# Kernel optimization log

Hardware: AMD Instinct MI355X
Metric: run time of the kernel (lower is better)

Reference implementation:

```python
"""Hybrid diffusion / flow-matching backbone, one inference step (4 interleaved layers).

Layer i uses token mixer (i mod 2): even layers = multi-scale pooling mixer (PoolFormer style),
odd layers = bidirectional retention in chunkwise-recurrent form (RetNet style). Every layer is
followed by a squared-ReLU MLP. Each sub-layer is pre-RMSNorm with adaLN shift/scale/gate taken
from SiLU(cond) through a per-layer linear map (cond = c for latent tokens, c_ctx for context tokens).
Context tokens are an un-noised prefix of the same trunk: they read only context tokens; latent
retention scans start from the final context states of their own direction; pooling treats the
context and the latent as separate sequences.

Inputs:
  x_prompt  (BATCH, SEQ, D_MODEL)          context tokens of new requests (group i)
  x_sample  (DEC_BATCH, DEC_SEQ, D_MODEL)  noisy latent tokens, flattened GRID_W-wide grid (group ii)
  state_ret (DEC_BATCH, N_RET_LAYERS, 2, RET_HEADS, RET_DK, RET_DV)  cached final context retention
            states per retention layer, direction axis = (forward, backward), for PAST_LEN context tokens
  c         (DEC_BATCH, D_MODEL)           conditioning vectors of the denoising requests
  c_ctx     (D_MODEL,)                     learned constant conditioning of context tokens
  ... weights.
Output tuple:
  (y_prompt  (BATCH, SEQ, D_MODEL),
   y_sample  (DEC_BATCH, DEC_SEQ, D_MODEL),
   new_state_ret (BATCH, N_RET_LAYERS, 2, RET_HEADS, RET_DK, RET_DV))
"""
import jax, jax.numpy as jnp
from jax import lax

D_MODEL = 1024
BATCH = 16
SEQ = 256
DEPTH = 4
DEC_BATCH = 2
DEC_SEQ = 4096

GRID_W = 64
N_MIXERS = 2
N_POOL_LAYERS = (DEPTH + 1) // 2
N_RET_LAYERS = DEPTH // 2
POOL_WINDOWS = (2, 4, 8, 16)
POOL_GROUPS = 4
POOL_GC = D_MODEL // POOL_GROUPS
RET_HEADS = 4
RET_DK = D_MODEL // RET_HEADS
RET_DV = 2 * RET_DK
RET_HK = RET_HEADS * RET_DK
RET_HV = RET_HEADS * RET_DV
RET_IN = 2 * RET_HK + 2 * RET_HV
RET_CHUNK = 128
D_FF = 4 * D_MODEL
ROPE_BASE = 10000.0
NORM_EPS = 1e-6
GN_EPS = 1e-5
N_MOD = 6


def rmsnorm(x, w):
    xf = x.astype(jnp.float32)
    y = xf * lax.rsqrt(jnp.mean(jnp.square(xf), axis=-1, keepdims=True) + NORM_EPS)
    return (y * w.astype(jnp.float32)).astype(x.dtype)


def pool_mean_1d(x, w, axis):
    """Centred window mean of width w along `axis` (offsets [-w//2, w - w//2 - 1]), clipped at the
    boundary and divided by the number of valid positions; cumulative-sum form. Returns float32."""
    L = x.shape[axis]
    cs = jnp.cumsum(x.astype(jnp.float32), axis=axis)
    cs = jnp.pad(cs, [(1, 0) if a == axis else (0, 0) for a in range(x.ndim)])
    t = jnp.arange(L)
    lo = jnp.clip(t - w // 2, 0, L)
    hi = jnp.clip(t - w // 2 + w, 0, L)
    s = jnp.take(cs, hi, axis=axis) - jnp.take(cs, lo, axis=axis)
    cnt_shape = [L if a == axis else 1 for a in range(x.ndim)]
    cnt = (hi - lo).astype(jnp.float32).reshape(cnt_shape)
    return s / cnt


def pool_mixer(h, pw, pb, ps, grid):
    """Multi-scale pooling mixer: group g takes (mean over window POOL_WINDOWS[g]) - token, then a
    per-group linear map, then a per-channel scale. Latent tokens pool over a centred w x w grid
    window; context tokens pool over a centred 1-D window."""
    B, L, _ = h.shape
    outs = []
    for g, w in enumerate(POOL_WINDOWS):
        xg = h[..., g * POOL_GC:(g + 1) * POOL_GC]
        if grid:
            rows = L // GRID_W
            xr = xg.reshape(B, rows, GRID_W, POOL_GC)
            m = pool_mean_1d(pool_mean_1d(xr, w, 1), w, 2).reshape(B, L, POOL_GC)
        else:
            m = pool_mean_1d(xg, w, 1)
        d = (m - xg.astype(jnp.float32)).astype(h.dtype)
        outs.append(d @ pw[g] + pb[g])
    return jnp.concatenate(outs, axis=-1) * ps


def rope_2d(x):
    """Axial 2-D rotary on (B, H, L, DK): first half of DK rotated by grid row, second by column."""
    L = x.shape[2]
    t = jnp.arange(L)
    row = (t // GRID_W).astype(jnp.float32)
    col = (t % GRID_W).astype(jnp.float32)
    half = RET_DK // 2
    quarter = half // 2
    freqs = ROPE_BASE ** (-jnp.arange(quarter, dtype=jnp.float32) / quarter)

    def rot(xa, pos):
        ang = pos[:, None] * freqs[None, :]
        cos = jnp.cos(ang).astype(x.dtype)
        sin = jnp.sin(ang).astype(x.dtype)
        x1, x2 = xa[..., :quarter], xa[..., quarter:]
        return jnp.concatenate([x1 * cos - x2 * sin, x2 * cos + x1 * sin], axis=-1)

    return jnp.concatenate([rot(x[..., :half], row), rot(x[..., half:], col)], axis=-1)


def retention_chunked(q, k, v, log_gamma, s0, strict):
    """Chunkwise-recurrent retention. q,k (B,H,L,DK), v (B,H,L,DV), log_gamma (H,), s0 (B,H,DK,DV).
    S_n = gamma S_{n-1} + k_n^T v_n ; o_n = q_n S_n (strict=True excludes the diagonal term).
    Returns o (B,H,L,DV) float32 and the final state (B,H,DK,DV) float32."""
    b, h, L, _ = q.shape
    dv = v.shape[-1]
    n = L // RET_CHUNK

    def to_chunks(a):
        return jnp.moveaxis(a.astype(jnp.float32).reshape(b, h, n, RET_CHUNK, a.shape[-1]), 2, 0)

    qc, kc, vc = to_chunks(q), to_chunks(k), to_chunks(v)
    idx = jnp.arange(RET_CHUNK, dtype=jnp.float32)
    diff = idx[:, None] - idx[None, :]
    mask = (diff > 0) if strict else (diff >= 0)
    lg = log_gamma.astype(jnp.float32)
    dmat = jnp.where(mask[None], jnp.exp(lg[:, None, None] * jnp.maximum(diff, 0.0)[None]), 0.0)
    xi = jnp.exp(lg[:, None] * (idx + 1.0)[None])[:, :, None]
    zeta = jnp.exp(lg[:, None] * (RET_CHUNK - 1.0 - idx)[None])[:, :, None]
    g_chunk = jnp.exp(lg * RET_CHUNK)[:, None, None]

    def step(S, inp):
        qb, kb, vb = inp
        scores = jnp.einsum('bhid,bhjd->bhij', qb, kb) * dmat
        o = jnp.einsum('bhij,bhje->bhie', scores, vb) + jnp.einsum('bhid,bhde->bhie', qb * xi, S)
        S = g_chunk * S + jnp.einsum('bhjd,bhje->bhde', kb * zeta, vb)
        return S, o

    s_fin, oc = lax.scan(step, s0.astype(jnp.float32), (qc, kc, vc))
    o = jnp.moveaxis(oc, 0, 2).reshape(b, h, L, dv)
    return o, s_fin


def retention_mixer(h, w_in, decay_exp, gn_w, w_out, s0_f, s0_b, grid):
    """Bidirectional multi-scale retention: forward scan (with diagonal) + backward scan (strict),
    separate per-direction decays, per-head GroupNorm, swish output gate, output projection."""
    B, L, _ = h.shape
    proj = h @ w_in
    q, k, v, g = jnp.split(proj, [RET_HK, 2 * RET_HK, 2 * RET_HK + RET_HV], axis=-1)

    def heads(a, d):
        return a.reshape(B, L, RET_HEADS, d).transpose(0, 2, 1, 3)

    q = heads(q, RET_DK)
    k = heads(k, RET_DK) * (RET_DK ** -0.5)
    v = heads(v, RET_DV)
    if grid:
        q = rope_2d(q)
        k = rope_2d(k)
    lg = jnp.log1p(-jnp.exp2(-decay_exp.astype(jnp.float32)))
    o_f, s_f = retention_chunked(q, k, v, lg[0], s0_f, False)
    o_b, s_b = retention_chunked(q[:, :, ::-1], k[:, :, ::-1], v[:, :, ::-1], lg[1], s0_b, True)
    o = o_f + o_b[:, :, ::-1]
    mu = jnp.mean(o, axis=-1, keepdims=True)
    var = jnp.mean(jnp.square(o - mu), axis=-1, keepdims=True)
    o = (o - mu) * lax.rsqrt(var + GN_EPS) * gn_w.astype(jnp.float32)[:, None, :]
    o = o.transpose(0, 2, 1, 3).reshape(B, L, RET_HV).astype(h.dtype)
    out = (jax.nn.silu(g) * o) @ w_out
    return out, s_f, s_b


def sq_relu_mlp(h, w1, w2):
    return jnp.square(jax.nn.relu(h @ w1)) @ w2


def trunk(x, cond, state_ret, grid, w_ada, b_ada, norm_mix_w, norm_mlp_w, pool_w, pool_b,
          pool_scale, ret_w_in, ret_decay, ret_gn_w, ret_w_out, mlp_w1, mlp_w2, final_norm_w):
    """Runs DEPTH layers. cond (B or 1, D). state_ret None => context path (zero initial scan
    states, returns stacked final states); otherwise latent path starting from cached states."""
    B = x.shape[0]
    new_states = []
    for i in range(DEPTH):
        j = i // N_MIXERS
        mod = (jax.nn.silu(cond) @ w_ada[i] + b_ada[i])[:, None, :]
        sh_a, sc_a, g_a, sh_m, sc_m, g_m = jnp.split(mod, N_MOD, axis=-1)
        h = rmsnorm(x, norm_mix_w[i]) * (1 + sc_a) + sh_a
        if i % N_MIXERS == 0:
            mix = pool_mixer(h, pool_w[j], pool_b[j], pool_scale[j], grid)
        else:
            if state_ret is None:
                s0 = jnp.zeros((B, RET_HEADS, RET_DK, RET_DV), jnp.float32)
                s0_f, s0_b = s0, s0
            else:
                s0_f, s0_b = state_ret[:, j, 0], state_ret[:, j, 1]
            mix, s_f, s_b = retention_mixer(h, ret_w_in[j], ret_decay[j], ret_gn_w[j], ret_w_out[j],
                                            s0_f, s0_b, grid)
            if state_ret is None:
                new_states.append(jnp.stack([s_f, s_b], axis=1))
        x = x + g_a * mix
        h = rmsnorm(x, norm_mlp_w[i]) * (1 + sc_m) + sh_m
        x = x + g_m * sq_relu_mlp(h, mlp_w1[i], mlp_w2[i])
    y = rmsnorm(x, final_norm_w)
    if state_ret is None:
        return y, jnp.stack(new_states, axis=1)
    return y, None


def setup_inputs(seed: int = 0) -> dict:
    key = jax.random.key(seed)
    ks = jax.random.split(key, 20)
    f32 = jnp.float32
    nrm = lambda k, s: jax.random.normal(k, s, f32)
    return {
        "x_prompt": nrm(ks[0], (BATCH, SEQ, D_MODEL)),
        "x_sample": nrm(ks[1], (DEC_BATCH, DEC_SEQ, D_MODEL)),
        "state_ret": 0.5 * nrm(ks[2], (DEC_BATCH, N_RET_LAYERS, 2, RET_HEADS, RET_DK, RET_DV)),
        "c": nrm(ks[3], (DEC_BATCH, D_MODEL)),
        "c_ctx": nrm(ks[4], (D_MODEL,)),
        "w_ada": 0.5 * D_MODEL ** -0.5 * nrm(ks[5], (DEPTH, D_MODEL, N_MOD * D_MODEL)),
        "b_ada": 0.01 * nrm(ks[6], (DEPTH, N_MOD * D_MODEL)),
        "norm_mix_w": 1.0 + 0.05 * nrm(ks[7], (DEPTH, D_MODEL)),
        "norm_mlp_w": 1.0 + 0.05 * nrm(ks[8], (DEPTH, D_MODEL)),
        "pool_w": POOL_GC ** -0.5 * nrm(ks[9], (N_POOL_LAYERS, POOL_GROUPS, POOL_GC, POOL_GC)),
        "pool_b": 0.01 * nrm(ks[10], (N_POOL_LAYERS, POOL_GROUPS, POOL_GC)),
        "pool_scale": 1.0 + 0.1 * nrm(ks[11], (N_POOL_LAYERS, D_MODEL)),
        "ret_w_in": D_MODEL ** -0.5 * nrm(ks[12], (N_RET_LAYERS, D_MODEL, RET_IN)),
        "ret_decay": 5.0 + jnp.arange(RET_HEADS, dtype=f32)[None, None, :]
                     + 0.1 * nrm(ks[13], (N_RET_LAYERS, 2, RET_HEADS)),
        "ret_gn_w": 1.0 + 0.05 * nrm(ks[14], (N_RET_LAYERS, RET_HEADS, RET_DV)),
        "ret_w_out": RET_HV ** -0.5 * nrm(ks[15], (N_RET_LAYERS, RET_HV, D_MODEL)),
        "mlp_w1": D_MODEL ** -0.5 * nrm(ks[16], (DEPTH, D_MODEL, D_FF)),
        "mlp_w2": D_FF ** -0.5 * nrm(ks[17], (DEPTH, D_FF, D_MODEL)),
        "final_norm_w": 1.0 + 0.05 * nrm(ks[18], (D_MODEL,)),
    }


def reference(x_prompt, x_sample, state_ret, c, c_ctx, w_ada, b_ada, norm_mix_w, norm_mlp_w,
              pool_w, pool_b, pool_scale, ret_w_in, ret_decay, ret_gn_w, ret_w_out, mlp_w1,
              mlp_w2, final_norm_w):
    y_prompt, new_state_ret = trunk(x_prompt, c_ctx[None, :], None, False, w_ada, b_ada,
                                    norm_mix_w, norm_mlp_w, pool_w, pool_b, pool_scale, ret_w_in,
                                    ret_decay, ret_gn_w, ret_w_out, mlp_w1, mlp_w2, final_norm_w)
    y_sample, _ = trunk(x_sample, c, state_ret, True, w_ada, b_ada, norm_mix_w, norm_mlp_w,
                        pool_w, pool_b, pool_scale, ret_w_in, ret_decay, ret_gn_w, ret_w_out,
                        mlp_w1, mlp_w2, final_norm_w)
    return (y_prompt, y_sample, new_state_ret)
```

## Files before the change

### kernel.hip

```cpp
#include <hip/hip_runtime.h>
#include <hip/hip_cooperative_groups.h>
#include <cstdio>
#include <cstdint>
namespace cg = cooperative_groups;

#define LAS __attribute__((address_space(3)))
typedef unsigned short bf16_t;
typedef short bf16x8 __attribute__((ext_vector_type(8)));
typedef float f32x4 __attribute__((ext_vector_type(4)));
typedef float f32x2 __attribute__((ext_vector_type(2)));
typedef unsigned u32x4 __attribute__((ext_vector_type(4)));
typedef unsigned u32x2 __attribute__((ext_vector_type(2)));

constexpr int D = 1024, FF = 4096, T_CTX = 4096, T = 12288, RIN = 6144, HV = 2048, NMOD = 6144;
constexpr float NORM_EPS = 1e-6f, GN_EPS = 1e-5f;
constexpr int NWAVES = 8, NTHREADS = 512;
constexpr size_t MiB = 1u << 20;
constexpr size_t WS_W1T = 0, WS_W2T = 32 * MiB, WS_WINT = 64 * MiB, WS_WOUTT = 88 * MiB, WS_PWT = 96 * MiB, WS_MODP = 97 * MiB, WS_MOD = 102 * MiB,
                 WS_TAB = 103 * MiB, WS_X = 104 * MiB, WS_HB = 152 * MiB, WS_Q = 176 * MiB, WS_K = 200 * MiB, WS_V = 224 * MiB, WS_G = 272 * MiB,
                 WS_O = 320 * MiB, WS_VT = 416 * MiB, WS_SBUF = 464 * MiB, WS_END = 624 * MiB;
constexpr size_t WS_KT = WS_O + 48 * MiB  , WS_DBUF = WS_G, WS_A = WS_O, WS_HF32 = WS_O, WS_VS = WS_O + 48 * MiB, WS_H = WS_SBUF;
constexpr size_t WS_BAR = WS_MOD + 512 * 1024;
constexpr size_t WS_ROWSS = WS_TAB + 128 * 1024;
constexpr size_t WS_BIASP = WS_VS, WS_BIASU = WS_MOD + 528 * 1024, WS_BIASI = WS_BIASU + 4 * 3 * 4096 * 4;
// ... 91 lines not shown
        const int row0 = u.pm * BM + wr * 64 + fr, col0 = u.pn * BM + wc * 32 + 8 * fq;
        const int cv = u.pm < 16 ? 0 : (u.pm < 32 ? 1 : 2);
#pragma unroll
        for (int bj = 0; bj < 2; ++bj)
#pragma unroll
            for (int n = 0; n < 2; ++n) {
                const int co = col0 + bj * HALF + 4 * n;
                const f32x4 gv = *(const f32x4*)(gate + cv * 6144 + co);
#pragma unroll
                for (int ai = 0; ai < 2; ++ai)
#pragma unroll
                    for (int m = 0; m < 4; ++m) { f32x4* px = (f32x4*)(X + (size_t)(row0 + ai * HALF + m * 16) * 1024 + co); f32x4 xv = *px; xv = xv + gv * acc[ai][bj][m][n]; *px = xv; } }
    }
};
struct EpiRes192 {
    static constexpr bool PERM = false, AFTER_DRAIN = false;
    float* X; int nh; bf16_t* HB; float* rowss; const PG8_LAS float* tab; mutable int ord;
    __device__ __forceinline__ void operator()(const f32x4 (&acc)[2][2][3][2], const Unit& u, int wr, int wc, int fr, int fq) const {
        const int row0 = u.pm * 192 + wr * 48 + fr, col0 = u.pn * BM + wc * 32 + 8 * fq;
        const PG8_LAS float* tb = tab + ord * 1536 + wc * 32 + 8 * fq; ++ord;
        float ss[2][3];
#pragma unroll
        for (int ai = 0; ai < 2; ++ai)
#pragma unroll
            for (int m = 0; m < 3; ++m) ss[ai][m] = 0.f;
#pragma unroll
        for (int bj = 0; bj < 2; ++bj) {
            f32x4 xin[2][2][3];
#pragma unroll
            for (int n = 0; n < 2; ++n)
#pragma unroll
                for (int ai = 0; ai < 2; ++ai)
#pragma unroll
                    for (int m = 0; m < 3; ++m) xin[n][ai][m] = *(const f32x4*)(X + (size_t)(row0 + ai * 96 + m * 16) * 1024 + col0 + bj * HALF + 4 * n);
#pragma unroll
            for (int n = 0; n < 2; ++n) {
                const int co = col0 + bj * HALF + 4 * n, cl = bj * HALF + 4 * n;
                const f32x4 g0 = *(const PG8_LAS f32x4*)(tb + cl), g1 = *(const PG8_LAS f32x4*)(tb + 256 + cl), g2 = *(const PG8_LAS f32x4*)(tb + 512 + cl);
                const f32x4 w0 = *(const PG8_LAS f32x4*)(tb + 768 + cl), w1 = *(const PG8_LAS f32x4*)(tb + 1024 + cl), w2 = *(const PG8_LAS f32x4*)(tb + 1280 + cl);
#pragma unroll
                for (int ai = 0; ai < 2; ++ai)
#pragma unroll
                    for (int m = 0; m < 3; ++m) { const int row = row0 + ai * 96 + m * 16; const f32x4 gv = row < 4096 ? g0 : (row < 8192 ? g1 : g2);
                        f32x4 xv = xin[n][ai][m]; xv = xv + gv * acc[ai][bj][m][n]; *(f32x4*)(X + (size_t)row * 1024 + co) = xv;
                        if (nh) { const f32x4 wv = row < 4096 ? w0 : (row < 8192 ? w1 : w2); const f32x4 y = xv * wv;
                            ss[ai][m] += (xv[0] * xv[0] + xv[1] * xv[1]) + (xv[2] * xv[2] + xv[3] * xv[3]);
                            u32x2 o; o.x = cvt_pk_bf16(y[0], y[1]); o.y = cvt_pk_bf16(y[2], y[3]); *(u32x2*)(HB + (size_t)row * 1024 + co) = o; } } } }
        if (nh) {
#pragma unroll
            for (int ai = 0; ai < 2; ++ai)
#pragma unroll
                for (int m = 0; m < 3; ++m) { float v = ss[ai][m]; v += __shfl_xor(v, 16); v += __shfl_xor(v, 32);
                    if (fq == 0) rowss[(size_t)(row0 + ai * 96 + m * 16) * 16 + u.pn * 4 + wc] = v; } }
    }
};
struct EpiFinal192 {
    static constexpr bool PERM = false, AFTER_DRAIN = true;
    const float* X; float* out; const float* fnw; const PG8_LAS float* tab; unsigned* gstat; unsigned* gflag;
    __device__ __forceinline__ void operator()(const f32x4 (&)[2][2][3][2], const Unit&, int, int, int, int) const {}
    __device__ __forceinline__ void fused(const f32x4 (&acc)[2][2][3][2], const Unit& u, int wr, int wc, int fr, int fq, PG8_LAS unsigned char* lds, int wid, int lane) const {
        const int row0 = u.pm * 192 + wr * 48 + fr, col0 = u.pn * BM + wc * 32 + 8 * fq;
        const PG8_LAS float* tb = tab + wc * 32 + 8 * fq;
        PG8_LAS float* red = (PG8_LAS float*)lds;
        PG8_LAS float* rsl = (PG8_LAS float*)(lds + 4096);
        const int tid = wid * 64 + lane;
        f32x4 xv[2][2][2][3]; float ss[2][3];
#pragma unroll
        for (int ai = 0; ai < 2; ++ai)
#pragma unroll
            for (int m = 0; m < 3; ++m) ss[ai][m] = 0.f;
#pragma unroll
        for (int bj = 0; bj < 2; ++bj) {
#pragma unroll
            for (int n = 0; n < 2; ++n)
#pragma unroll
                for (int ai = 0; ai < 2; ++ai)
#pragma unroll
                    for (int m = 0; m < 3; ++m) xv[bj][n][ai][m] = *(const f32x4*)(X + (size_t)(row0 + ai * 96 + m * 16) * 1024 + col0 + bj * HALF + 4 * n);
#pragma unroll
            for (int n = 0; n < 2; ++n) { const int cl = bj * HALF + 4 * n;
                const f32x4 g0 = *(const PG8_LAS f32x4*)(tb + cl), g1 = *(const PG8_LAS f32x4*)(tb + 256 + cl), g2 = *(const PG8_LAS f32x4*)(tb + 512 + cl);
#pragma unroll
                for (int ai = 0; ai < 2; ++ai)
#pragma unroll
                    for (int m = 0; m < 3; ++m) { const int row = row0 + ai * 96 + m * 16; const f32x4 gv = row < 4096 ? g0 : (row < 8192 ? g1 : g2);
                        const f32x4 x = xv[bj][n][ai][m] + gv * acc[ai][bj][m][n]; xv[bj][n][ai][m] = x;
                        ss[ai][m] += (x[0] * x[0] + x[1] * x[1]) + (x[2] * x[2] + x[3] * x[3]); } } }
#pragma unroll
        for (int ai = 0; ai < 2; ++ai)
#pragma unroll
            for (int m = 0; m < 3; ++m) { float v = ss[ai][m]; v += __shfl_xor(v, 16); v += __shfl_xor(v, 32);
                if (fq == 0) red[(wr * 48 + ai * 96 + m * 16 + fr) * 4 + wc] = v; }
        __syncthreads();
        const int unit = u.pm * 4 + u.pn; float part = 0.f;
        if (tid < 192) { part = (red[tid * 4] + red[tid * 4 + 1]) + (red[tid * 4 + 2] + red[tid * 4 + 3]);
            __hip_atomic_store(gstat + (size_t)unit * 192 + tid, __builtin_bit_cast(unsigned, part), __ATOMIC_RELAXED, __HIP_MEMORY_SCOPE_AGENT); }
        asm volatile("s_waitcnt vmcnt(0)" ::: "memory");
        __syncthreads();
        if (tid == 0) {
            __hip_atomic_store(gflag + unit, 1u, __ATOMIC_RELAXED, __HIP_MEMORY_SCOPE_AGENT);
#pragma unroll
            for (int q = 0; q < 4; ++q) { unsigned sp = 0;
                while (__hip_atomic_load(gflag + u.pm * 4 + q, __ATOMIC_RELAXED, __HIP_MEMORY_SCOPE_AGENT) != 1u) { __builtin_amdgcn_s_sleep(2); if (++sp > (1u << 20)) break; } }
            __builtin_amdgcn_fence(__ATOMIC_ACQUIRE, "agent");
            asm volatile("s_waitcnt vmcnt(0)" ::: "memory"); }
        __syncthreads();
        if (tid < 192) { float tot = 0.f;
#pragma unroll
            for (int q = 0; q < 4; ++q) tot += (q == u.pn) ? part : __builtin_bit_cast(float, __hip_atomic_load(gstat + (size_t)(u.pm * 4 + q) * 192 + tid, __ATOMIC_RELAXED, __HIP_MEMORY_SCOPE_AGENT));
            rsl[tid] = rsqrtf(tot * (1.f / 1024.f) + 1e-6f); }
        __syncthreads();
#pragma unroll
        for (int bj = 0; bj < 2; ++bj)
#pragma unroll
            for (int n = 0; n < 2; ++n) { const int co = col0 + bj * HALF + 4 * n; const f32x4 wv = *(const f32x4*)(fnw + co);
#pragma unroll
                for (int ai = 0; ai < 2; ++ai)
#pragma unroll
                    for (int m = 0; m < 3; ++m) { const int rl = wr * 48 + ai * 96 + m * 16 + fr; const f32x4 y = xv[bj][n][ai][m] * rsl[rl] * wv;
                        __builtin_nontemporal_store(y, (f32x4*)(out + (size_t)(u.pm * 192 + rl) * 1024 + co)); } }
    }
};
struct EpiPool {
    static constexpr bool PERM = false, AFTER_DRAIN = false;
    float* X; const float* xp; const float* xs; int first; const float* gate; const float* pb; const float* ps; const float* nw; const float* sc; bf16_t* HB; float* rowss;
    __device__ __forceinline__ void operator()(const f32x4 (&acc)[2][2][4][2], const Unit& u, int wr, int wc, int fr, int fq) const {
        const int g = u.pn, tile = u.pm - g * 48;
        const int row0 = tile * BM + wr * 64 + fr, col0 = g * BM + wc * 32 + 8 * fq;
        const int cv = tile < 16 ? 0 : (tile < 32 ? 1 : 2);
        const float* xold = first ? (tile < 16 ? xp : xs - (size_t)T_CTX * 1024) : X;
#pragma unroll
        for (int ai = 0; ai < 2; ++ai)
#pragma unroll
            for (int m = 0; m < 4; ++m) { const int row = row0 + ai * HALF + m * 16; float ssv = 0.f;
                f32x4 xin[2][2];
#pragma unroll
                for (int bj = 0; bj < 2; ++bj)
#pragma unroll
                    for (int n = 0; n < 2; ++n) xin[bj][n] = *(const f32x4*)(xold + (size_t)row * 1024 + col0 + bj * HALF + 4 * n);
#pragma unroll
                for (int bj = 0; bj < 2; ++bj)
#pragma unroll
                    for (int n = 0; n < 2; ++n) { const int co = col0 + bj * HALF + 4 * n; const size_t ro = (size_t)row * 1024 + co;
                        const f32x4 gv = *(const f32x4*)(gate + cv * 6144 + co), bv = *(const f32x4*)(pb + co), sv = *(const f32x4*)(ps + co);
                        const f32x4 wv = *(const f32x4*)(nw + co) * (*(const f32x4*)(sc + cv * 6144 + co) + 1.f);
                        f32x4 xv = xin[bj][n]; xv = xv + gv * ((acc[ai][bj][m][n] + bv) * sv); *(f32x4*)(X + ro) = xv;
                        const f32x4 y = xv * wv; ssv += (xv[0] * xv[0] + xv[1] * xv[1]) + (xv[2] * xv[2] + xv[3] * xv[3]);
                        u32x2 o; o.x = cvt_pk_bf16(y[0], y[1]); o.y = cvt_pk_bf16(y[2], y[3]); *(u32x2*)(HB + ro) = o; }
                ssv += __shfl_xor(ssv, 16); ssv += __shfl_xor(ssv, 32);
                if (fq == 0) rowss[(size_t)row * 16 + g * 4 + wc] = ssv; }
    }
};
struct EpiInproj {
    static constexpr bool PERM = false, AFTER_DRAIN = false;
    bf16_t *Q, *K, *V, *Gt; const float* rope; const PG8_LAS float* tab; mutable int ord;
    __device__ __forceinline__ void operator()(const f32x4 (&acc)[2][2][4][2], const Unit& u, int wr, int wc, int fr, int fq) const {
        const int pn = u.pn, row0 = u.pm * BM + wr * 64 + fr;
        const PG8_LAS float* rt = tab + ord * 512 + wr * 64 + fr; const PG8_LAS float* bp = tab + ord * 512 + 256; ++ord;
        float rstd[2][4];
#pragma unroll
        for (int ai = 0; ai < 2; ++ai)
#pragma unroll
            for (int m = 0; m < 4; ++m) rstd[ai][m] = rt[ai * HALF + m * 16];
        if (pn < 8) {
            bf16_t* dst = (pn < 4 ? Q : K) + (pn & 3) * 256;
            const float sc = pn < 4 ? 1.f : 0.0625f;
            const bool lat = u.pm >= 16;
            const int i0 = 16 * wc + 4 * fq;
#pragma unroll
            for (int ai = 0; ai < 2; ++ai)
#pragma unroll
                for (int m = 0; m < 4; ++m) { const int row = row0 + ai * HALF + m * 16; const int t = (row - T_CTX) & 4095;
#pragma unroll
// ... 438 lines not shown
__device__ __forceinline__ void phase_r1(const Ctx& c, int jr) {
    LAS unsigned char* vT = c.lds;
    LAS float* zl = (LAS float*)(c.lds + 2 * 17408);
    const bf16_t* KTg = (const bf16_t*)(c.ws + WS_KT); const bf16_t* VTg = (const bf16_t*)(c.ws + WS_VT);
    bf16_t* sb = (bf16_t*)(c.ws + WS_SBUF); const float* pwt = (const float*)(c.ws + WS_TAB + TAB_POW);
    const int tid = c.tid, w = c.wave, lane = c.lane, fr = lane & 15, fq = lane >> 4;
    const int nb = c.G, half = nb / 2; const bool lat = c.bid < half;
    const int ntask = lat ? 128 : 1024;
#ifndef R1_CTX_BLOCKS
#define R1_CTX_BLOCKS (nb - half)
#endif
    int bb = lat ? c.bid : c.bid - half; const int nbl = lat ? half : R1_CTX_BLOCKS;
    for (int tq = (lat || bb < nbl) ? bb : ntask; tq < ntask; tq += nbl) {
        int tk = tq;
        if (nbl == 128) { const int x = bb & 7, r = bb >> 3; tk = lat ? ((x * 2 + (r >> 3)) * 8 + (r & 7)) : (((r * 8 + x) * 8) + (tq >> 7)); }
        const int es = tk & 7, dir = (tk >> 3) & 1, h = (tk >> 4) & 3, s = tk >> 6;
        const int nch = lat ? 32 : 2, tok_base = lat ? T_CTX + s * 4096 : s * 256, slot_base = lat ? 32 + s * 32 : s * 2;
        const float* pw = pwt + ((jr * 2 + dir) * 4 + h) * 132; const float gC = pw[128];
        f32x4 acc[2][4];
#pragma unroll
        for (int md = 0; md < 2; ++md)
#pragma unroll
            for (int ne = 0; ne < 4; ++ne) {
                if (lat) { const float* sp = inp(c, I_STATE) + ((size_t)(((s * 2 + jr) * 2 + dir) * 4 + h) * 256 + 32 * w + 8 * fq + 4 * md) * 512 + 64 * es + 16 * ne + fr;
                    acc[md][ne] = (f32x4){sp[0], sp[512], sp[1024], sp[1536]}; }
                else acc[md][ne] = (f32x4){0.f, 0.f, 0.f, 0.f}; }
        bf16x8 A0[2][4], A1[2][4]; u32x4 vraw[2];
        { const int c0 = dir ? nch - 1 : 0, c1 = dir ? nch - 2 : 1;
          __syncthreads();
          if (tid < 132) zl[tid] = pw[tid];
          R1_LOADV(vraw, tok_base + c0 * 128); R1_LOADA(A0, tok_base + c0 * 128);
          __syncthreads();
          R1_WRITEV(vraw, 0);
          R1_LOADV(vraw, tok_base + c1 * 128); R1_LOADA(A1, tok_base + c1 * 128); }
        for (int ci2 = 0; ci2 < nch; ci2 += 2) { R1_STEP(ci2, A0); R1_STEP(ci2 + 1, A1); }
        if (!lat) { float* op = c.out + (size_t)T * 1024 + ((size_t)(((s * 2 + jr) * 2 + dir) * 4 + h) * 256 + 32 * w + 8 * fq) * 512 + 64 * es + fr;
#pragma unroll
            for (int md = 0; md < 2; ++md)
#pragma unroll
                for (int ne = 0; ne < 4; ++ne)
#pragma unroll
                    for (int r = 0; r < 4; ++r) __builtin_nontemporal_store(acc[md][ne][r], op + (size_t)(4 * md + r) * 512 + 16 * ne); }
    }
}
__device__ __forceinline__ void phase_r2(const Ctx& c, int jr) {
    LAS unsigned char* lds = c.lds;
    LAS unsigned char* Pm = lds;
    LAS unsigned char* Ab = lds + 34816;
    LAS unsigned char* Bb = lds + 34816 + 2 * 18432;
    LAS float* pwl = (LAS float*)(lds + 34816 + 2 * 18432 + 2 * 36864);
    const bf16_t* Qg = (const bf16_t*)(c.ws + WS_Q); const bf16_t* Kg = (const bf16_t*)(c.ws + WS_K); const bf16_t* VTg = (const bf16_t*)(c.ws + WS_VT);
    const bf16_t* sb = (const bf16_t*)(c.ws + WS_SBUF); const float* pwt = (const float*)(c.ws + WS_TAB + TAB_POW); bf16_t* Og = (bf16_t*)(c.ws + WS_O);
    const int tid = c.tid, w = c.wave, lane = c.lane, fr = lane & 15, fq = lane >> 4, wi = w >> 2, wj = w & 3;
    for (int task = c.bid; task < 768; task += c.G) {
        const int eh = task & 1, h = (task >> 1) & 3, slot = task >> 3, tok0 = slot * 128;
        const bool lat = slot >= 32; const bool has_f = lat || (slot & 1) == 1, has_b = lat || (slot & 1) == 0;
        const bf16_t* qrow = Qg + (size_t)tok0 * 1024 + h * 256; const bf16_t* krow = Kg + (size_t)tok0 * 1024 + h * 256;
        const bf16_t* vrow = VTg + (size_t)(h * 512 + eh * 256) * T + tok0;
        const bf16_t* sgf = sb + sbuf_index(slot, h, 0) * 131072; const bf16_t* sgb = sb + sbuf_index(slot, h, 1) * 131072;
        u32x4 RA[6], RB[6];
        const int r16 = tid >> 3, c16 = tid & 7, l16 = r16 * 144 + c16 * 16;
        const int ln = tid & 63, wq = tid >> 6;
        const int soff = ((((4 * eh + (wq >> 3)) * 8 + (wq & 1)) * 4 + ((wq >> 1) & 3)) * 64 + ln) * 8;
        const int NT = 6 + (has_f ? 4 : 0) + (has_b ? 4 : 0);
#define R2_TILE(n) ((n) < 6 ? (n) : (has_f ? (n) : (n) + 4))
#define R2_LOAD_P(t_, R) do { _Pragma("unroll") for (int i = 0; i < 2; ++i) { R[i] = *(const u32x4*)(qrow + (size_t)(r16 + 64 * i) * 1024 + (t_) * 64 + c16 * 8); R[2 + i] = *(const u32x4*)(krow + (size_t)(r16 + 64 * i) * 1024 + (t_) * 64 + c16 * 8); } } while (0)
#define R2_LOAD_V(t_, R) do { _Pragma("unroll") for (int i = 0; i < 4; ++i) R[i] = *(const u32x4*)(vrow + (size_t)(r16 + 64 * i) * T + ((t_) - 4) * 64 + c16 * 8); } while (0)
#define R2_LOAD_S(tile, R) do { const int t_ = (tile); const int kd = (t_ - 6) & 3; const bf16_t* sg = (t_ >= 10 ? sgb : sgf) + soff + (size_t)kd * 4096; \
        _Pragma("unroll") for (int i = 0; i < 4; ++i) R[i] = *(const u32x4*)(sg + (size_t)i * 16384); \
        _Pragma("unroll") for (int i = 0; i < 2; ++i) R[4 + i] = *(const u32x4*)(qrow + (size_t)(r16 + 64 * i) * 1024 + kd * 64 + c16 * 8); } while (0)
#define R2_WRITE_P(R, buf) do { LAS unsigned char* A_ = Ab + (buf) * 18432; LAS unsigned char* B_ = Bb + (buf) * 36864; \
        _Pragma("unroll") for (int i = 0; i < 2; ++i) { *(LAS u32x4*)(A_ + l16 + i * 64 * 144) = R[i]; *(LAS u32x4*)(B_ + l16 + i * 64 * 144) = R[2 + i]; } } while (0)
#define R2_WRITE_V(R, buf) do { LAS unsigned char* B_ = Bb + (buf) * 36864; _Pragma("unroll") for (int i = 0; i < 4; ++i) *(LAS u32x4*)(B_ + l16 + i * 64 * 144) = R[i]; } while (0)
#define R2_WRITE_S(tile, R, buf) do { const int t_ = (tile); LAS unsigned char* A_ = Ab + (buf) * 18432; LAS unsigned char* B_ = Bb + (buf) * 36864; \
        _Pragma("unroll") for (int i = 0; i < 4; ++i) *(LAS u32x4*)(B_ + (wq + 8 * i) * 1024 + ln * 16) = R[i]; \
        _Pragma("unroll") for (int i = 0; i < 2; ++i) { const u32x4 v = R[4 + i]; \
            const float xi = t_ >= 10 ? pwl[132 + 128 - (r16 + 64 * i)] : pwl[r16 + 64 * i + 1]; u32x4 o; \
            o.x = cvt_pk_bf16(bf2f(v.x & 0xffffu) * xi, bf2f(v.x >> 16) * xi); o.y = cvt_pk_bf16(bf2f(v.y & 0xffffu) * xi, bf2f(v.y >> 16) * xi); \
            o.z = cvt_pk_bf16(bf2f(v.z & 0xffffu) * xi, bf2f(v.z >> 16) * xi); o.w = cvt_pk_bf16(bf2f(v.w & 0xffffu) * xi, bf2f(v.w >> 16) * xi); \
            *(LAS u32x4*)(A_ + l16 + i * 64 * 144) = o; } } while (0)
#define R2_MMA_P(cur) do { LAS unsigned char* A_ = Ab + (cur) * 18432; LAS unsigned char* B_ = Bb + (cur) * 36864; \
    _Pragma("unroll") for (int kk = 0; kk < 2; ++kk) { bf16x8 a[2], b[4]; \
        _Pragma("unroll") for (int mj = 0; mj < 2; ++mj) a[mj] = *(const LAS bf16x8*)(B_ + (32 * wj + 16 * mj + fr) * 144 + kk * 64 + fq * 16); \
        _Pragma("unroll") for (int ni = 0; ni < 4; ++ni) b[ni] = *(const LAS bf16x8*)(A_ + (64 * wi + 16 * ni + fr) * 144 + kk * 64 + fq * 16); \
        _Pragma("unroll") for (int mj = 0; mj < 2; ++mj) _Pragma("unroll") for (int ni = 0; ni < 4; ++ni) pacc[mj][ni] = MFMA16(a[mj], b[ni], pacc[mj][ni]); } } while (0)
#define R2_MMA_OS(cur, bptr, bstride) do { LAS unsigned char* B_ = Bb + (cur) * 36864; \
    _Pragma("unroll") for (int kk = 0; kk < 2; ++kk) { bf16x8 b[4]; \
        _Pragma("unroll") for (int ni = 0; ni < 4; ++ni) b[ni] = *(const LAS bf16x8*)((bptr) + (64 * wi + 16 * ni + fr) * (bstride) + kk * 64 + fq * 16); \
        _Pragma("unroll") for (int me = 0; me < 4; me += 2) { const bf16x8 a0 = *(const LAS bf16x8*)(B_ + ((4 * wj + me) * 2 + kk) * 1024 + lane * 16), a1 = *(const LAS bf16x8*)(B_ + ((4 * wj + me + 1) * 2 + kk) * 1024 + lane * 16); \
            _Pragma("unroll") for (int ni = 0; ni < 4; ++ni) oacc[me][ni] = MFMA16(a0, b[ni], oacc[me][ni]); \
            _Pragma("unroll") for (int ni = 0; ni < 4; ++ni) oacc[me + 1][ni] = MFMA16(a1, b[ni], oacc[me + 1][ni]); } } } while (0)
#define R2_MMA_O(cur, bptr, bstride) do { LAS unsigned char* B_ = Bb + (cur) * 36864; \
    _Pragma("unroll") for (int kk = 0; kk < 2; ++kk) { bf16x8 b[4]; \
        _Pragma("unroll") for (int ni = 0; ni < 4; ++ni) b[ni] = *(const LAS bf16x8*)((bptr) + (64 * wi + 16 * ni + fr) * (bstride) + kk * 64 + fq * 16); \
        _Pragma("unroll") for (int me = 0; me < 4; me += 2) { const bf16x8 a0 = *(const LAS bf16x8*)(B_ + (64 * wj + 16 * me + fr) * 144 + kk * 64 + fq * 16), a1 = *(const LAS bf16x8*)(B_ + (64 * wj + 16 * me + 16 + fr) * 144 + kk * 64 + fq * 16); \
            _Pragma("unroll") for (int ni = 0; ni < 4; ++ni) oacc[me][ni] = MFMA16(a0, b[ni], oacc[me][ni]); \
            _Pragma("unroll") for (int ni = 0; ni < 4; ++ni) oacc[me + 1][ni] = MFMA16(a1, b[ni], oacc[me + 1][ni]); } } } while (0)
        __syncthreads();
        { int t2 = tid; asm volatile("" : "+v"(t2));
          if (t2 < 264) { const int dd = t2 >= 132 ? 1 : 0, n = t2 - dd * 132; pwl[t2] = pwt[((jr * 2 + dd) * 4 + h) * 132 + n]; } }
        R2_LOAD_P(0, RA); R2_LOAD_P(1, RB); R2_WRITE_P(RA, 0); R2_LOAD_P(2, RA);
        __syncthreads();
        {
            f32x4 pacc[2][4];
#pragma unroll
            for (int a = 0; a < 2; ++a)
#pragma unroll
// ... 186 lines not shown
                                inp(c, I_NMLP) + l * 1024, mod + (size_t)(l * 3) * NMOD + 4 * 1024, (bf16_t*)(ws + WS_HB), (float*)(ws + WS_ROWSS)};
                pg8::gemm_phase<pg8::EpiPool, pg8::PoolOrder, true, true>(c.lds, g, S, E, c.tid);
            }
            PH_END;
        } else {
            if (PH_ON) { FRESH;
                pg8::Gemm g{(const bf16_t*)(ws + WS_HB), (const bf16_t*)(ws + WS_WINT) + (size_t)j2 * RIN * 1024, T, RIN, 1024};
                pg8::EpiInproj E{(bf16_t*)(ws + WS_Q), (bf16_t*)(ws + WS_K), (bf16_t*)(ws + WS_V), (bf16_t*)(ws + WS_G), (const float*)(ws + WS_TAB + TAB_ROPE), (const LAS float*)(c.lds + 132 * 1024), 0};
                if (G == 256) { pg8::InprojOrder S; S.init(G, c.bid);
                    stage_rstd_bias(c, S, (const float*)(ws + WS_ROWSS), (const float*)(ws + WS_BIASI) + (size_t)j2 * 3 * RIN, RIN);
                    pg8::gemm_phase<pg8::EpiInproj, pg8::InprojOrder, true, true>(c.lds, g, S, E, c.tid); }
                else { pg8::StaticOrder S; S.init(T, RIN, G, c.bid);
                    stage_rstd_bias(c, S, (const float*)(ws + WS_ROWSS), (const float*)(ws + WS_BIASI) + (size_t)j2 * 3 * RIN, RIN);
                    pg8::gemm_phase<pg8::EpiInproj, pg8::StaticOrder, true, true>(c.lds, g, S, E, c.tid); }
            }
            PH_END;
            if (PH_ON) { for (int r_ = 0; r_ < REP_TR; ++r_) { FRESH; phase_tr(c); } }
            PH_END;
            if (PH_ON) { for (int r_ = 0; r_ < REP_R1; ++r_) { FRESH; phase_r1(c, j2); }
                { FRESH;
                  if (G == 256 && c.bid >= 128) { const int idx = c.bid - 128;
                    __syncthreads();
                    pg8::Gemm g{(const bf16_t*)(ws + WS_HB), (const bf16_t*)(ws + WS_WINT) + (size_t)j2 * RIN * 1024, T, RIN, 1024};
                    pg8::SingleOrder S{idx & 15, 16 + (idx >> 4)};
                    pg8::EpiInproj E{(bf16_t*)(ws + WS_Q), (bf16_t*)(ws + WS_K), (bf16_t*)(ws + WS_V), (bf16_t*)(ws + WS_G), (const float*)(ws + WS_TAB + TAB_ROPE), (const LAS float*)(c.lds + 132 * 1024), 0};
                    stage_rstd_bias(c, S, (const float*)(ws + WS_ROWSS), (const float*)(ws + WS_BIASI) + (size_t)j2 * 3 * RIN, RIN);
                    pg8::gemm_phase<pg8::EpiInproj, pg8::SingleOrder, true, true>(c.lds, g, S, E, c.tid); } } }
            PH_END;
            if (PH_ON) { for (int r_ = 0; r_ < REP_R2; ++r_) { FRESH; phase_r2(c, j2); } }
            PH_END;
            if (PH_ON) { FRESH;
                pg8::Gemm g{(const bf16_t*)(ws + WS_A), (const bf16_t*)(ws + WS_WOUTT) + (size_t)j2 * 1024 * HV, T, 1024, HV};
                pg8::StaticOrder S; S.init(T, 1024, G, c.bid); S.nM = T / 192; S.nwg = S.nM * S.nN;
                pg8::EpiRes192 E{(float*)(ws + WS_X), 1, (bf16_t*)(ws + WS_HB), (float*)(ws + WS_ROWSS), (const LAS float*)(c.lds + 132 * 1024), 0};
                stage_res_vectors(c, S, mod + (size_t)(l * 3) * NMOD + 2 * 1024, 1, inp(c, I_NMLP) + l * 1024, mod + (size_t)(l * 3) * NMOD + 4 * 1024);
                pg8::gemm_phase<pg8::EpiRes192, pg8::StaticOrder, true, true, 3>(c.lds, g, S, E, c.tid);
            }
            PH_END;
        }
        if (PH_ON) { FRESH;
            pg8::Gemm g{(const bf16_t*)(ws + WS_HB), (const bf16_t*)(ws + WS_W1T) + (size_t)l * 4096 * 1024, T, FF, 1024};
            pg8::StaticOrder S; S.init(T, FF, G, c.bid);
            pg8::EpiUp E{(bf16_t*)(ws + WS_H), (const LAS float*)(c.lds + 132 * 1024), 0};
            stage_rstd_bias(c, S, (const float*)(ws + WS_ROWSS), (const float*)(ws + WS_BIASU) + (size_t)l * 3 * 4096, 4096);
            for (int r_ = 0; r_ < REP_GEMM_UP; ++r_) { E.ord = 0; pg8::gemm_phase<pg8::EpiUp, pg8::StaticOrder, true, true>(c.lds, g, S, E, c.tid); }
        }
        PH_END;
        if (PH_ON) { FRESH;
            pg8::Gemm g{(const bf16_t*)(ws + WS_H), (const bf16_t*)(ws + WS_W2T) + (size_t)l * 1024 * 4096, T, 1024, FF};
            pg8::StaticOrder S; S.init(T, 1024, G, c.bid); S.nM = T / 192; S.nwg = S.nM * S.nN;
            pg8::EpiRes192 E{(float*)(ws + WS_X), (l & 1) == 0 ? 1 : 0, (bf16_t*)(ws + WS_HB), (float*)(ws + WS_ROWSS), (const LAS float*)(c.lds + 132 * 1024), 0};
            stage_res_vectors(c, S, mod + (size_t)(l * 3) * NMOD + 5 * 1024, (l & 1) == 0 ? 1 : 0, inp(c, I_NMIX) + ((l + 1) & 3) * 1024, mod + (size_t)(((l + 1) & 3) * 3) * NMOD + 1 * 1024);
            for (int r_ = 1; r_ < REP_GEMM_DOWN; ++r_) { pg8::EpiRes192 E2{(float*)(ws + WS_O), 0, (bf16_t*)(ws + WS_HB), (float*)(ws + WS_ROWSS), (const LAS float*)(c.lds + 132 * 1024), 0}; pg8::gemm_phase<pg8::EpiRes192, pg8::StaticOrder, true, true, 3>(c.lds, g, S, E2, c.tid); }
            if (l == 3 && G == 256) {
                pg8::EpiFinal192 EF{(const float*)(ws + WS_X), c.out, inp(c, I_FNW), (const LAS float*)(c.lds + 132 * 1024), (unsigned*)(ws + WS_MODP + MiB), (unsigned*)(ws + WS_BAR + 16384 + 3072)};
                pg8::gemm_phase<pg8::EpiFinal192, pg8::StaticOrder, false, true, 3>(c.lds, g, S, EF, c.tid);
            } else {
            pg8::gemm_phase<pg8::EpiRes192, pg8::StaticOrder, true, true, 3>(c.lds, g, S, E, c.tid);
            if (l == 3) { xcd_barrier(bar); phase_norm<2>(c, 0, 0, 0); } }
        }
        if (l != 3) PH_END;
    }
constexpr int N_PHASES = 3 + 2 * 6 + 2 * 7;
__global__ void __launch_bounds__(NTHREADS) fwd_megakernel(Params p) {
    extern __shared__ __attribute__((aligned(16))) unsigned char lds_raw[];
    cg::grid_group grid = cg::this_grid();
    LAS unsigned char* const lds = (LAS unsigned char*)lds_raw;
    if (p.ph_hi < 0) grid.sync();
    volatile LAS unsigned* const bst = (volatile LAS unsigned*)(lds + LDS_BAR_OFF);
    if (threadIdx.x < 4) bst[threadIdx.x] = 0u;
    __syncthreads();
    XcdBarrier bar = xcd_barrier_post((unsigned*)(p.ws + WS_BAR), bst);
    bar.w0 = __builtin_amdgcn_readfirstlane((int)threadIdx.x >> 6);
    int ph = 0;
    if (PH_ON) { for (int r_ = 0; r_ < REP_P0; ++r_) { FRESH; phase_p0(c); } }
    PH_END;
    if (PH_ON) { FRESH; phase_p0b(c); }
    PH_END;
    if (PH_ON) { for (int r_ = 0; r_ < REP_P0C; ++r_) { FRESH; phase_p0c(c); } }
    PH_END;
    run_layer<0>(p, lds, bar, ph); run_layer<1>(p, lds, bar, ph); run_layer<2>(p, lds, bar, ph); run_layer<3>(p, lds, bar, ph);
}

extern "C" void kernel_launch(void* const* d_in, const int* in_sizes, int n_in, void* d_out, int out_size, void* d_ws, size_t ws_size, hipStream_t stream) {
    static int grid = 0;
    if (grid == 0) {
        if (n_in != 19 || ws_size < WS_END) { fprintf(stderr, "kernel_launch: unexpected n_in %d / ws_size %zu\n", n_in, ws_size); grid = -1; return; }
        int dev = 0, cus = 0, per_cu = 0;
        hipGetDevice(&dev); hipDeviceGetAttribute(&cus, hipDeviceAttributeMultiprocessorCount, dev);
        if (hipFuncSetAttribute((const void*)fwd_megakernel, hipFuncAttributeMaxDynamicSharedMemorySize, LDS_BYTES) != hipSuccess) { fprintf(stderr, "kernel_launch: hipFuncSetAttribute failed\n"); grid = -1; return; }
        if (hipOccupancyMaxActiveBlocksPerMultiprocessor(&per_cu, (const void*)fwd_megakernel, NTHREADS, LDS_BYTES) != hipSuccess || per_cu < 1) { fprintf(stderr, "kernel_launch: occupancy query says %d\n", per_cu); per_cu = 1; }
        (void)hipGetLastError();
        grid = cus;
    }
    if (grid < 0) return;
    if (hipMemsetAsync((char*)d_ws + WS_BAR, 0, 16384 + 4096, stream) != hipSuccess) { fprintf(stderr, "kernel_launch: memset of barrier words failed\n"); return; }
    Params p{};
    for (int i = 0; i < 19; ++i) p.in[i] = (const float*)d_in[i];
    p.out = (float*)d_out; p.ws = (unsigned char*)d_ws;
#if MULTI_LAUNCH
    for (int k = 0; k < N_PHASES; ++k) { p.ph_lo = k; p.ph_hi = k + 1; hipLaunchKernelGGL(fwd_megakernel, dim3(grid), dim3(NTHREADS), LDS_BYTES, stream, p); }
#else
    p.ph_lo = 0; p.ph_hi = N_PHASES;
    void* args[] = {&p};
    hipError_t e = hipLaunchCooperativeKernel((const void*)fwd_megakernel, dim3(grid), dim3(NTHREADS), args, LDS_BYTES, stream);
    if (e != hipSuccess) fprintf(stderr, "kernel_launch: cooperative launch failed: %s (grid %d)\n", hipGetErrorString(e), grid);
#endif
}
```

Baseline: 2.094 ms.

## Drop fused final-norm GEMM epilogue and remap retention task order for locality

```diff
diff --git a/kernel.hip b/kernel.hip
--- a/kernel.hip
+++ b/kernel.hip
@@ -167,73 +167,6 @@
 #pragma unroll
                 for (int m = 0; m < 3; ++m) { float v = ss[ai][m]; v += __shfl_xor(v, 16); v += __shfl_xor(v, 32);
                     if (fq == 0) rowss[(size_t)(row0 + ai * 96 + m * 16) * 16 + u.pn * 4 + wc] = v; } }
-    }
-};
-struct EpiFinal192 {
-    static constexpr bool PERM = false, AFTER_DRAIN = true;
-    const float* X; float* out; const float* fnw; const PG8_LAS float* tab; unsigned* gstat; unsigned* gflag;
-    __device__ __forceinline__ void operator()(const f32x4 (&)[2][2][3][2], const Unit&, int, int, int, int) const {}
-    __device__ __forceinline__ void fused(const f32x4 (&acc)[2][2][3][2], const Unit& u, int wr, int wc, int fr, int fq, PG8_LAS unsigned char* lds, int wid, int lane) const {
-        const int row0 = u.pm * 192 + wr * 48 + fr, col0 = u.pn * BM + wc * 32 + 8 * fq;
-        const PG8_LAS float* tb = tab + wc * 32 + 8 * fq;
-        PG8_LAS float* red = (PG8_LAS float*)lds;
-        PG8_LAS float* rsl = (PG8_LAS float*)(lds + 4096);
-        const int tid = wid * 64 + lane;
-        f32x4 xv[2][2][2][3]; float ss[2][3];
-#pragma unroll
-        for (int ai = 0; ai < 2; ++ai)
-#pragma unroll
-            for (int m = 0; m < 3; ++m) ss[ai][m] = 0.f;
-#pragma unroll
-        for (int bj = 0; bj < 2; ++bj) {
-#pragma unroll
-            for (int n = 0; n < 2; ++n)
-#pragma unroll
-                for (int ai = 0; ai < 2; ++ai)
-#pragma unroll
-                    for (int m = 0; m < 3; ++m) xv[bj][n][ai][m] = *(const f32x4*)(X + (size_t)(row0 + ai * 96 + m * 16) * 1024 + col0 + bj * HALF + 4 * n);
-#pragma unroll
-            for (int n = 0; n < 2; ++n) { const int cl = bj * HALF + 4 * n;
-                const f32x4 g0 = *(const PG8_LAS f32x4*)(tb + cl), g1 = *(const PG8_LAS f32x4*)(tb + 256 + cl), g2 = *(const PG8_LAS f32x4*)(tb + 512 + cl);
-#pragma unroll
-                for (int ai = 0; ai < 2; ++ai)
-#pragma unroll
-                    for (int m = 0; m < 3; ++m) { const int row = row0 + ai * 96 + m * 16; const f32x4 gv = row < 4096 ? g0 : (row < 8192 ? g1 : g2);
-                        const f32x4 x = xv[bj][n][ai][m] + gv * acc[ai][bj][m][n]; xv[bj][n][ai][m] = x;
-                        ss[ai][m] += (x[0] * x[0] + x[1] * x[1]) + (x[2] * x[2] + x[3] * x[3]); } } }
-#pragma unroll
-        for (int ai = 0; ai < 2; ++ai)
-#pragma unroll
-            for (int m = 0; m < 3; ++m) { float v = ss[ai][m]; v += __shfl_xor(v, 16); v += __shfl_xor(v, 32);
-                if (fq == 0) red[(wr * 48 + ai * 96 + m * 16 + fr) * 4 + wc] = v; }
-        __syncthreads();
-        const int unit = u.pm * 4 + u.pn; float part = 0.f;
-        if (tid < 192) { part = (red[tid * 4] + red[tid * 4 + 1]) + (red[tid * 4 + 2] + red[tid * 4 + 3]);
-            __hip_atomic_store(gstat + (size_t)unit * 192 + tid, __builtin_bit_cast(unsigned, part), __ATOMIC_RELAXED, __HIP_MEMORY_SCOPE_AGENT); }
-        asm volatile("s_waitcnt vmcnt(0)" ::: "memory");
-        __syncthreads();
-        if (tid == 0) {
-            __hip_atomic_store(gflag + unit, 1u, __ATOMIC_RELAXED, __HIP_MEMORY_SCOPE_AGENT);
-#pragma unroll
-            for (int q = 0; q < 4; ++q) { unsigned sp = 0;
-                while (__hip_atomic_load(gflag + u.pm * 4 + q, __ATOMIC_RELAXED, __HIP_MEMORY_SCOPE_AGENT) != 1u) { __builtin_amdgcn_s_sleep(2); if (++sp > (1u << 20)) break; } }
-            __builtin_amdgcn_fence(__ATOMIC_ACQUIRE, "agent");
-            asm volatile("s_waitcnt vmcnt(0)" ::: "memory"); }
-        __syncthreads();
-        if (tid < 192) { float tot = 0.f;
-#pragma unroll
-            for (int q = 0; q < 4; ++q) tot += (q == u.pn) ? part : __builtin_bit_cast(float, __hip_atomic_load(gstat + (size_t)(u.pm * 4 + q) * 192 + tid, __ATOMIC_RELAXED, __HIP_MEMORY_SCOPE_AGENT));
-            rsl[tid] = rsqrtf(tot * (1.f / 1024.f) + 1e-6f); }
-        __syncthreads();
-#pragma unroll
-        for (int bj = 0; bj < 2; ++bj)
-#pragma unroll
-            for (int n = 0; n < 2; ++n) { const int co = col0 + bj * HALF + 4 * n; const f32x4 wv = *(const f32x4*)(fnw + co);
-#pragma unroll
-                for (int ai = 0; ai < 2; ++ai)
-#pragma unroll
-                    for (int m = 0; m < 3; ++m) { const int rl = wr * 48 + ai * 96 + m * 16 + fr; const f32x4 y = xv[bj][n][ai][m] * rsl[rl] * wv;
-                        __builtin_nontemporal_store(y, (f32x4*)(out + (size_t)(u.pm * 192 + rl) * 1024 + co)); } }
     }
 };
 struct EpiPool {
@@ -778,7 +711,9 @@
     const bf16_t* Qg = (const bf16_t*)(c.ws + WS_Q); const bf16_t* Kg = (const bf16_t*)(c.ws + WS_K); const bf16_t* VTg = (const bf16_t*)(c.ws + WS_VT);
     const bf16_t* sb = (const bf16_t*)(c.ws + WS_SBUF); const float* pwt = (const float*)(c.ws + WS_TAB + TAB_POW); bf16_t* Og = (bf16_t*)(c.ws + WS_O);
     const int tid = c.tid, w = c.wave, lane = c.lane, fr = lane & 15, fq = lane >> 4, wi = w >> 2, wj = w & 3;
-    for (int task = c.bid; task < 768; task += c.G) {
+    for (int task0 = c.bid; task0 < 768; task0 += c.G) {
+        int task = task0;
+        if (c.G == 256) task = ((((task0 >> 8) * 128) + ((c.bid >> 4) << 3 | (c.bid & 7))) << 1) | ((c.bid >> 3) & 1);
         const int eh = task & 1, h = (task >> 1) & 3, slot = task >> 3, tok0 = slot * 128;
         const bool lat = slot >= 32; const bool has_f = lat || (slot & 1) == 1, has_b = lat || (slot & 1) == 0;
         const bf16_t* qrow = Qg + (size_t)tok0 * 1024 + h * 256; const bf16_t* krow = Kg + (size_t)tok0 * 1024 + h * 256;
@@ -1071,16 +1006,11 @@
             pg8::EpiRes192 E{(float*)(ws + WS_X), (l & 1) == 0 ? 1 : 0, (bf16_t*)(ws + WS_HB), (float*)(ws + WS_ROWSS), (const LAS float*)(c.lds + 132 * 1024), 0};
             stage_res_vectors(c, S, mod + (size_t)(l * 3) * NMOD + 5 * 1024, (l & 1) == 0 ? 1 : 0, inp(c, I_NMIX) + ((l + 1) & 3) * 1024, mod + (size_t)(((l + 1) & 3) * 3) * NMOD + 1 * 1024);
             for (int r_ = 1; r_ < REP_GEMM_DOWN; ++r_) { pg8::EpiRes192 E2{(float*)(ws + WS_O), 0, (bf16_t*)(ws + WS_HB), (float*)(ws + WS_ROWSS), (const LAS float*)(c.lds + 132 * 1024), 0}; pg8::gemm_phase<pg8::EpiRes192, pg8::StaticOrder, true, true, 3>(c.lds, g, S, E2, c.tid); }
-            if (l == 3 && G == 256) {
-                pg8::EpiFinal192 EF{(const float*)(ws + WS_X), c.out, inp(c, I_FNW), (const LAS float*)(c.lds + 132 * 1024), (unsigned*)(ws + WS_MODP + MiB), (unsigned*)(ws + WS_BAR + 16384 + 3072)};
-                pg8::gemm_phase<pg8::EpiFinal192, pg8::StaticOrder, false, true, 3>(c.lds, g, S, EF, c.tid);
-            } else {
             pg8::gemm_phase<pg8::EpiRes192, pg8::StaticOrder, true, true, 3>(c.lds, g, S, E, c.tid);
-            if (l == 3) { xcd_barrier(bar); phase_norm<2>(c, 0, 0, 0); } }
         }
-        if (l != 3) PH_END;
-    }
-constexpr int N_PHASES = 3 + 2 * 6 + 2 * 7;
+        PH_END;
+    }
+constexpr int N_PHASES = 3 + 2 * 6 + 2 * 7 + 1;
 __global__ void __launch_bounds__(NTHREADS) fwd_megakernel(Params p) {
     extern __shared__ __attribute__((aligned(16))) unsigned char lds_raw[];
     cg::grid_group grid = cg::this_grid();
@@ -1099,6 +1029,7 @@
     if (PH_ON) { for (int r_ = 0; r_ < REP_P0C; ++r_) { FRESH; phase_p0c(c); } }
     PH_END;
     run_layer<0>(p, lds, bar, ph); run_layer<1>(p, lds, bar, ph); run_layer<2>(p, lds, bar, ph); run_layer<3>(p, lds, bar, ph);
+    if (PH_ON) { FRESH; phase_norm<2>(c, 0, 0, 0); }
 }
 
 extern "C" void kernel_launch(void* const* d_in, const int* in_sizes, int n_in, void* d_out, int out_size, void* d_ws, size_t ws_size, hipStream_t stream) {
```

Result: no change. 2.068 ms (-1.2%).
